# Kernel optimization log

Hardware: AMD Instinct MI355X
Metric: run time of the kernel (lower is better)

## Reference

```python
"""Hybrid decoder layer with parallel head groups (Hymba-style), DEPTH layers.

Per layer:
  h = RMSNorm_pre(x)
  one combined input projection h @ W_in, columns partitioned among head groups:
    group A (chunked gMLP spatial gating, 4 channel groups x 128): u, v
    group B (sliding-window GQA with sinks + T5 relative bias, 4 q heads / 2 kv heads x 64): q, k, v
    group C (cross-attention into 256 memory tokens, 4 heads x 64): q
    SiLU gate path z of the full mixing width (Mamba-style widening)
  y = concat(A, B, C) * silu(z);  x = x + RMSNorm_post(y @ W_out)
Inputs: x (BATCH, SEQ, D_MODEL), mem (BATCH, MEM_LEN, D_MODEL) plus per-layer weights
stacked on a leading DEPTH axis and one relative-bias table shared by all layers.
Output: (BATCH, SEQ, D_MODEL).
"""
import jax, jax.numpy as jnp
from jax import lax
import numpy as np

D_MODEL = 1024
BATCH = 16
SEQ = 2048
DEPTH = 1

MEM_LEN = 256
HEAD_DIM = 64
CHUNK = 128
A_GROUPS = 4
A_WIDTH = D_MODEL // 2
A_GROUP_W = A_WIDTH // A_GROUPS
SWA_HEADS = 4
SWA_KV_HEADS = 2
SWA_WIDTH = SWA_HEADS * HEAD_DIM
SWA_KV_WIDTH = SWA_KV_HEADS * HEAD_DIM
WINDOW = 128
MEM_HEADS = 4
MEM_WIDTH = MEM_HEADS * HEAD_DIM
MIX_WIDTH = A_WIDTH + SWA_WIDTH + MEM_WIDTH
IN_WIDTH = 2 * A_WIDTH + SWA_WIDTH + 2 * SWA_KV_WIDTH + MEM_WIDTH + MIX_WIDTH
N_BUCKETS = 32
MAX_DISTANCE = 128
EPS = 1e-6
NEG = -1e30


def rms_norm(x, g):
    xf = x.astype(jnp.float32)
    y = xf * lax.rsqrt(jnp.mean(xf * xf, axis=-1, keepdims=True) + EPS)
    return (y * g.astype(jnp.float32)).astype(x.dtype)


def t5_causal_buckets(dist):
    n = np.maximum(dist, 0)
    max_exact = N_BUCKETS // 2
    large = max_exact + (np.log(np.maximum(n, 1) / max_exact) / np.log(MAX_DISTANCE / max_exact)
                         * (N_BUCKETS - max_exact)).astype(np.int32)
    large = np.minimum(large, N_BUCKETS - 1)
    return np.where(n < max_exact, n, large).astype(np.int32)


def chunked_spatial_gating(u, v, v_g, v_b, w_s, b_s):
    b, s, _ = u.shape
    nc = s // CHUNK
    vg = v.reshape(b, s, A_GROUPS, A_GROUP_W).astype(jnp.float32)
    mu = jnp.mean(vg, axis=-1, keepdims=True)
    var = jnp.mean(jnp.square(vg - mu), axis=-1, keepdims=True)
    vg = (vg - mu) * lax.rsqrt(var + EPS)
    vg = vg * v_g.reshape(A_GROUPS, A_GROUP_W).astype(jnp.float32) + v_b.reshape(A_GROUPS, A_GROUP_W).astype(jnp.float32)
    vc = vg.astype(v.dtype).reshape(b, nc, CHUNK, A_GROUPS, A_GROUP_W)
    causal = jnp.tril(jnp.ones((CHUNK, CHUNK), dtype=w_s.dtype))
    w = w_s * causal[None]
    sv = jnp.einsum('gts,bnsgc->bntgc', w, vc) + b_s.T[None, None, :, :, None]
    return u * sv.reshape(b, s, A_WIDTH)


def sliding_window_attention(q, k, v, sinks, rel_bias):
    b, s, hq, dh = q.shape
    nb = s // CHUNK
    g = hq // SWA_KV_HEADS
    qb = q.reshape(b, nb, CHUNK, SWA_KV_HEADS, g, dh)

    def band(t):
        tb = t.reshape(b, nb, CHUNK, SWA_KV_HEADS, dh)
        prev = jnp.pad(tb, ((0, 0), (1, 0), (0, 0), (0, 0), (0, 0)))[:, :-1]
        return jnp.concatenate([prev, tb], axis=2)

    kb, vb = band(k), band(v)
    logits = jnp.einsum('bnqhgd,bnjhd->bnhgqj', qb, kb).astype(jnp.float32) * (dh ** -0.5)

    qi = np.arange(CHUNK)[:, None]
    kj = np.arange(2 * CHUNK)[None, :]
    dist = qi + CHUNK - kj
    blk = np.arange(nb)[:, None, None]
    valid = (dist >= 0) & (dist < WINDOW) & (blk * CHUNK + kj - CHUNK >= 0)
    buckets = t5_causal_buckets(dist)
    bias = rel_bias.astype(jnp.float32)[buckets]
    bias = jnp.transpose(bias, (2, 0, 1)).reshape(SWA_KV_HEADS, g, CHUNK, 2 * CHUNK)

    logits = jnp.where(valid[None, :, None, None], logits + bias[None, None], NEG)
    sink = sinks.astype(jnp.float32).reshape(1, 1, SWA_KV_HEADS, g, 1, 1)
    m = jnp.maximum(jnp.max(logits, axis=-1, keepdims=True), sink)
    p = jnp.exp(logits - m)
    probs = p / (jnp.sum(p, axis=-1, keepdims=True) + jnp.exp(sink - m))
    out = jnp.einsum('bnhgqj,bnjhd->bnqhgd', probs.astype(v.dtype), vb)
    return out.reshape(b, s, hq * dh)


def memory_cross_attention(q, mem_k, mem_v):
    b, s, h, dh = q.shape
    logits = jnp.einsum('bshd,bmhd->bhsm', q, mem_k).astype(jnp.float32) * (dh ** -0.5)
    probs = jax.nn.softmax(logits, axis=-1)
    out = jnp.einsum('bhsm,bmhd->bshd', probs.astype(mem_v.dtype), mem_v)
    return out.reshape(b, s, h * dh)


def setup_inputs(seed: int = 0) -> dict:
    key = jax.random.key(seed)
    ks = jax.random.split(key, 16)
    f32 = jnp.float32
    x = jax.random.normal(ks[0], (BATCH, SEQ, D_MODEL), f32)
    mem = jax.random.normal(ks[1], (BATCH, MEM_LEN, D_MODEL), f32)
    pre_norm_g = 1.0 + 0.05 * jax.random.normal(ks[2], (DEPTH, D_MODEL), f32)
    post_norm_g = 1.0 + 0.05 * jax.random.normal(ks[3], (DEPTH, D_MODEL), f32)
    mem_norm_g = 1.0 + 0.05 * jax.random.normal(ks[4], (DEPTH, D_MODEL), f32)
    w_in = jax.random.normal(ks[5], (DEPTH, D_MODEL, IN_WIDTH), f32) * D_MODEL ** -0.5
    w_mem_kv = jax.random.normal(ks[6], (DEPTH, D_MODEL, 2 * MEM_WIDTH), f32) * D_MODEL ** -0.5
    v_norm_g = 1.0 + 0.05 * jax.random.normal(ks[7], (DEPTH, A_WIDTH), f32)
    v_norm_b = 0.02 * jax.random.normal(ks[8], (DEPTH, A_WIDTH), f32)
    w_spatial = jax.random.normal(ks[9], (DEPTH, A_GROUPS, CHUNK, CHUNK), f32) * CHUNK ** -0.5
    b_spatial = 1.0 + 0.1 * jax.random.normal(ks[10], (DEPTH, A_GROUPS, CHUNK), f32)
    attn_sinks = 0.5 * jax.random.normal(ks[11], (DEPTH, SWA_HEADS), f32)
    rel_bias = 0.5 * jax.random.normal(ks[12], (N_BUCKETS, SWA_HEADS), f32)
    w_out = jax.random.normal(ks[13], (DEPTH, MIX_WIDTH, D_MODEL), f32) * MIX_WIDTH ** -0.5
    return {"x": x, "mem": mem, "pre_norm_g": pre_norm_g, "post_norm_g": post_norm_g,
            "mem_norm_g": mem_norm_g, "w_in": w_in, "w_mem_kv": w_mem_kv,
            "v_norm_g": v_norm_g, "v_norm_b": v_norm_b, "w_spatial": w_spatial,
            "b_spatial": b_spatial, "attn_sinks": attn_sinks, "rel_bias": rel_bias,
            "w_out": w_out}


def reference(x, mem, pre_norm_g, post_norm_g, mem_norm_g, w_in, w_mem_kv, v_norm_g, v_norm_b,
              w_spatial, b_spatial, attn_sinks, rel_bias, w_out):
    b, s, _ = x.shape
    m_len = mem.shape[1]
    split_at = np.cumsum([A_WIDTH, A_WIDTH, SWA_WIDTH, SWA_KV_WIDTH, SWA_KV_WIDTH, MEM_WIDTH]).tolist()
    for layer in range(DEPTH):
        h = rms_norm(x, pre_norm_g[layer])
        proj = h @ w_in[layer]
        a_u, a_v, sq, sk, sv, mq, z = jnp.split(proj, split_at, axis=-1)

        y_a = chunked_spatial_gating(jax.nn.gelu(a_u), jax.nn.gelu(a_v), v_norm_g[layer],
                                     v_norm_b[layer], w_spatial[layer], b_spatial[layer])

        y_b = sliding_window_attention(sq.reshape(b, s, SWA_HEADS, HEAD_DIM),
                                       sk.reshape(b, s, SWA_KV_HEADS, HEAD_DIM),
                                       sv.reshape(b, s, SWA_KV_HEADS, HEAD_DIM),
                                       attn_sinks[layer], rel_bias)

        mkv = rms_norm(mem, mem_norm_g[layer]) @ w_mem_kv[layer]
        mk, mv = jnp.split(mkv, 2, axis=-1)
        y_c = memory_cross_attention(mq.reshape(b, s, MEM_HEADS, HEAD_DIM),
                                     mk.reshape(b, m_len, MEM_HEADS, HEAD_DIM),
                                     mv.reshape(b, m_len, MEM_HEADS, HEAD_DIM))

        y = jnp.concatenate([y_a, y_b, y_c], axis=-1) * jax.nn.silu(z)
        x = x + rms_norm(y @ w_out[layer], post_norm_g[layer])
    return x
```

## Files before the change

kernel.hip:

```cpp
#include <hip/hip_runtime.h>
#include <cstdio>
#include <cstdint>

namespace pg8 {
#define PG8_LAS __attribute__((address_space(3)))
typedef unsigned short bf16_t;
typedef short bf16x8 __attribute__((ext_vector_type(8)));
typedef float f32x4 __attribute__((ext_vector_type(4)));
typedef unsigned u32x4 __attribute__((ext_vector_type(4)));
constexpr int BM = 256, BK = 64, HALF = 128, HTB = HALF * BK * 2, STAGE_BYTES = 8 * HTB, NXCD = 8, WGM = 8;

__host__ __device__ __forceinline__ int lds_byte(int r, int c) { const int st = (r >> 4) * 2 + (c >> 5), rr = r & 15, cc = c & 31, ob = rr * 64 + cc * 2; return st * 1024 + (ob ^ (((ob >> 9) & 1) << 5)); }
__host__ __device__ __forceinline__ void stage_rc(int b, int& R, int& C) { const int st = b / 1024, sb = b % 1024, swz = sb ^ (((sb >> 9) & 1) << 5); R = (st >> 1) * 16 + swz / 64; C = (st & 1) * 32 + (swz % 64) / 2; }
__host__ __device__ __forceinline__ int perm32(int rho) { const int n = rho >> 4, i = rho & 15; return 8 * (i >> 2) + 4 * n + (i & 3); }

struct Unit { int pm, pn; };
struct Gemm { const bf16_t* A; const bf16_t* Bt; int M, N, K; };

struct StaticOrder {
    int nM, nN, nwg, G, c, wgm;
    __host__ __device__ void init(int M, int N, int G_, int c_, int wgm_ = WGM) { nM = M / BM; nN = N / BM; nwg = nM * nN; G = G_; c = c_; wgm = wgm_; }
    __host__ __device__ void map(int wgid, Unit& u) const {
        { const int q = nwg / NXCD, r = nwg % NXCD, xcd = wgid % NXCD, off = wgid / NXCD; wgid = (xcd < r ? xcd * (q + 1) : r * (q + 1) + (xcd - r) * q) + off; }
        const int nig = wgm * nN, gid = wgid / nig, fm = gid * wgm, gsz = (nM - fm) < wgm ? (nM - fm) : wgm;
        u.pm = fm + ((wgid % nig) % gsz); u.pn = (wgid % nig) / gsz;
    }
    __host__ __device__ bool next(int i, Unit& u) const { const long L = (long)i * G + c; if (L >= nwg) return false; map((int)L, u); return true; }
    __device__ __forceinline__ void a_ready(const Unit&) const {}
    __device__ __forceinline__ void done(const Unit&) const {}
};
struct MergedOrder {
    StaticOrder S; int eM, eN, ePm0;
    __host__ __device__ bool next(int i, Unit& u) const {
        const int G = S.G, c = S.c, nfull = S.nwg / G, rem = S.nwg - nfull * G, nx = eM * eN;
        if (nfull < 1 || rem + 2 * nx > G) {
            if (S.next(i, u)) return true;
            const long L = (long)i * G + c - S.nwg; if (L >= (long)nx) return false;
            u.pm = ePm0 + (int)(L / eN); u.pn = S.nN + (int)(L % eN); return true;
        }
        if (c >= rem && c < rem + nx) {
            if (i < nfull - 1) return S.next(i, u);
            if (i > nfull - 1) return false;
            const int e = c - rem; u.pm = ePm0 + e / eN; u.pn = S.nN + e % eN; return true;
        }
        if (c >= rem + nx && c < rem + 2 * nx) {
            if (i < nfull) return S.next(i, u);
            if (i > nfull) return false;
            S.map((nfull - 1) * G + (c - nx), u); return true;
        }
        return S.next(i, u);
    }
    __device__ __forceinline__ void a_ready(const Unit&) const {}
    __device__ __forceinline__ void done(const Unit&) const {}
};

__device__ __forceinline__ unsigned cvt_pk_bf16(float lo, float hi) { unsigned r; asm volatile("v_cvt_pk_bf16_f32 %0, %1, %2" : "=v"(r) : "v"(lo), "v"(hi)); return r; }

template <class Epi, class Sched, bool ALIGN_EPI = false, bool SP2 = false>
__device__ __forceinline__ void gemm_phase(PG8_LAS unsigned char* lds, const Gemm g, const Sched& S, const Epi& E) {
    const int tid = threadIdx.x, wid = __builtin_amdgcn_readfirstlane(tid >> 6), lane = tid & 63, wr = wid >> 2, wc = wid & 3, fr = lane & 15, fq = lane >> 4;
    const int K = g.K, nt = K / BK;
    unsigned voffA[2], voffB[2];
#pragma unroll
    for (int i = 0; i < 2; ++i) { int R, C; stage_rc(tid * 16 + i * 8192, R, C); const int Rb = Epi::PERM ? ((R & ~31) + perm32(R & 31)) : R;
        voffA[i] = (unsigned)(R * K + C) * 2u; voffB[i] = (unsigned)(Rb * K + C) * 2u; }
    const size_t kstep = (size_t)(BK * 2);
    const size_t hstep = (size_t)HALF * K * 2;
    const size_t tstep = 2 * hstep;
    const unsigned ldsw = (unsigned)wid * 1024u;
    const int aoff = lds_byte(wr * 64 + fr, fq * 8), boff = lds_byte(wc * 32 + fr, fq * 8);
#define PG8_SA(b, h) (((b) * 2 + (h)) * HTB)
#define PG8_SB(b, h) ((4 + (b) * 2 + (h)) * HTB)
#define PG8_STAGE(bufoff, gbase, voff) do { _Pragma("unroll") for (int _i = 0; _i < 2; ++_i) \
        __builtin_amdgcn_global_load_lds((const unsigned*)((const char*)(gbase) + (voff)[_i]), (PG8_LAS unsigned*)(lds + (bufoff) + ldsw + _i * 8192), 16, 0, 0); } while (0)
#define PG8_LDA(dst, b, h) do { _Pragma("unroll") for (int m = 0; m < 4; ++m) _Pragma("unroll") for (int k = 0; k < 2; ++k) dst[m][k] = *(const PG8_LAS bf16x8*)(lds + PG8_SA(b, h) + aoff + m * 2048 + k * 1024); } while (0)
#define PG8_LDB(dst, b, h) do { _Pragma("unroll") for (int n = 0; n < 2; ++n) _Pragma("unroll") for (int k = 0; k < 2; ++k) dst[n][k] = *(const PG8_LAS bf16x8*)(lds + PG8_SB(b, h) + boff + n * 2048 + k * 1024); } while (0)
#define PG8_MMA(ai, bj, At, Bt) do { __builtin_amdgcn_s_setprio(1); _Pragma("unroll") for (int m = 0; m < 4; ++m) _Pragma("unroll") for (int n = 0; n < 2; ++n) _Pragma("unroll") for (int k = 0; k < 2; ++k) \
        acc[ai][bj][m][n] = __builtin_amdgcn_mfma_f32_16x16x32_bf16(Bt[n][k], At[m][k], acc[ai][bj][m][n], 0, 0, 0); __builtin_amdgcn_s_setprio(0); } while (0)
#define PG8_WAIT_V(n) asm volatile("s_waitcnt vmcnt(" #n ")" ::: "memory")
#define PG8_WAIT_L(n) asm volatile("s_waitcnt lgkmcnt(" #n ")" ::: "memory")
#define PG8_BAR __builtin_amdgcn_s_barrier()
#define PG8_SCHED __builtin_amdgcn_sched_barrier(0)
    Unit cur, nxt; int ui = 0;
    if (!S.next(0, cur)) return;
    f32x4 acc[2][2][4][2];
#pragma unroll
    for (int a = 0; a < 2; ++a)
#pragma unroll
        for (int b = 0; b < 2; ++b)
#pragma unroll
            for (int m = 0; m < 4; ++m)
#pragma unroll
                for (int n = 0; n < 2; ++n) acc[a][b][m][n] = (f32x4){0.f, 0.f, 0.f, 0.f};
    bf16x8 At[4][2], B0[2][2], B1[2][2];
    const char* cA = (const char*)g.A + (size_t)cur.pm * tstep; const char* cB = (const char*)g.Bt + (size_t)cur.pn * tstep;
    S.a_ready(cur);
    if constexpr (SP2) {
        PG8_STAGE(PG8_SB(0, 0), cB, voffB); PG8_STAGE(PG8_SB(0, 1), cB + hstep, voffB); PG8_STAGE(PG8_SA(0, 0), cA, voffA); PG8_STAGE(PG8_SA(0, 1), cA + hstep, voffA);
        if (wr == 1) PG8_BAR;
        PG8_WAIT_V(2); PG8_BAR;
        PG8_STAGE(PG8_SB(1, 0), cB + kstep, voffB); PG8_STAGE(PG8_SA(1, 0), cA + kstep, voffA); PG8_STAGE(PG8_SB(1, 1), cB + hstep + kstep, voffB);
        PG8_WAIT_V(6); PG8_BAR;
    } else {
        PG8_STAGE(PG8_SB(0, 0), cB, voffB); PG8_STAGE(PG8_SA(0, 0), cA, voffA); PG8_STAGE(PG8_SB(0, 1), cB + hstep, voffB); PG8_STAGE(PG8_SA(0, 1), cA + hstep, voffA);
        if (wr == 1) PG8_BAR;
        PG8_WAIT_V(4); PG8_BAR;
        PG8_STAGE(PG8_SB(1, 0), cB + kstep, voffB); PG8_STAGE(PG8_SA(1, 0), cA + kstep, voffA); PG8_STAGE(PG8_SB(1, 1), cB + hstep + kstep, voffB);
        PG8_WAIT_V(6); PG8_BAR;
    }
    for (;;) {
        const bool has_next = S.next(ui + 1, nxt);
// ... 156 lines not shown
    asm volatile("s_waitcnt vmcnt(0)" ::: "memory");
    __syncthreads();
    if (threadIdx.x == 0) {
        unsigned* bar = b.bar;
        __builtin_amdgcn_s_waitcnt(0);
        unsigned nloc = b.st[0], nx = b.st[1];
        if (nloc == 0u) { xcd_barrier_complete(bar, b.x, b.n, nloc, nx); b.st[0] = nloc; b.st[1] = nx; }
        const unsigned old = xb_add(&bar[XB_XSUB(b.x)], 1u);
        const unsigned gen = old / nloc;
        if (old + 1u == (gen + 1u) * nloc) {
            __builtin_amdgcn_fence(__ATOMIC_RELEASE, "agent");
            asm volatile("s_waitcnt vmcnt(0)" ::: "memory");
            const unsigned og = xb_add(&bar[XB_TOP], 1u);
            const unsigned tg = og / nx;
            if (og + 1u == (tg + 1u) * nx) xb_add(&bar[XB_TOPGEN], 1u);
            else XB_SPIN(xb_ld(&bar[XB_TOPGEN]) == tg, bar);
            __builtin_amdgcn_fence(__ATOMIC_ACQUIRE, "agent");
            xb_add(&bar[XB_XGEN(b.x)], 1u);
            asm volatile("s_waitcnt vmcnt(0)" ::: "memory");
        } else {
            XB_SPIN(xb_ld(&bar[XB_XGEN(b.x)]) == gen, bar);
            __builtin_amdgcn_fence(__ATOMIC_ACQUIRE, "agent");
            asm volatile("s_waitcnt vmcnt(0)" ::: "memory");
        }
    }
    __syncthreads();
}

struct Args {
    const float *x, *mem, *g_pre, *g_post, *g_mem, *w_in, *w_mkv, *vg, *vb, *wsp, *bsp, *sinks, *relb, *w_out;
    float* out; unsigned char* ws;
};

__device__ __forceinline__ void p0_transpose_item(const float* W, int K, int N, bf16_t* WT, int row_off, LAS float* scr, int item, int lane) {
    const int nblk = N / 32, kb = item / nblk, nb = item % nblk, k0 = 64 * kb, n0 = 32 * nb;
    float wv[32];
#pragma unroll
    for (int i = 0; i < 32; ++i) wv[i] = W[(size_t)(k0 + 2 * i + (lane >> 5)) * N + n0 + (lane & 31)];
#pragma unroll
    for (int i = 0; i < 32; ++i) scr[(2 * i + (lane >> 5)) * 33 + (lane & 31)] = wv[i];
    LDS_WAIT(); asm volatile("" ::: "memory");
    const int c = lane & 7;
#pragma unroll
    for (int j = 0; j < 4; ++j) { const int n = (lane >> 3) + 8 * j; const LAS float* s = scr + (8 * c) * 33 + n;
        v4u o; o.x = pk2(s[0 * 33], s[1 * 33]); o.y = pk2(s[2 * 33], s[3 * 33]); o.z = pk2(s[4 * 33], s[5 * 33]); o.w = pk2(s[6 * 33], s[7 * 33]);
        *(GAS v4u*)(WT + (size_t)(row_off + n0 + n) * K + k0 + 8 * c) = o; }
    LDS_WAIT(); asm volatile("" ::: "memory");
}
template <int NB> __device__ __forceinline__ void rms_rows_to_bf16(const float* src, const float* g, bf16_t* dst, int m0, int m1, int step, int lane) {
    if (m0 >= m1) return;
    const int mlast = m0 + ((m1 - 1 - m0) / step) * step;
    const GAS f32x4* gr = (const GAS f32x4*)g + lane;
    f32x4 gg[4];
#pragma unroll
    for (int j = 0; j < 4; ++j) gg[j] = gr[64 * j];
    f32x4 v[NB][4], nx[NB][4];
#pragma unroll
    for (int i = 0; i < NB; ++i) { const int mr = m0 + i * step < mlast ? m0 + i * step : mlast; const GAS f32x4* xr = (const GAS f32x4*)(src + (size_t)mr * D_MODEL) + lane;
#pragma unroll
        for (int j = 0; j < 4; ++j) v[i][j] = __builtin_nontemporal_load(&xr[64 * j]); }
    for (int m = m0; m < m1; m += NB * step) {
#pragma unroll
        for (int i = 0; i < NB; ++i) { const int mn = m + (NB + i) * step, mr = mn < mlast ? mn : mlast; const GAS f32x4* xr = (const GAS f32x4*)(src + (size_t)mr * D_MODEL) + lane;
#pragma unroll
            for (int j = 0; j < 4; ++j) nx[i][j] = __builtin_nontemporal_load(&xr[64 * j]); }
#pragma unroll
        for (int i = 0; i < NB; ++i) {
            const int mi = m + i * step;
            float s = 0.f;
#pragma unroll
            for (int j = 0; j < 4; ++j) s += (v[i][j].x * v[i][j].x + v[i][j].y * v[i][j].y) + (v[i][j].z * v[i][j].z + v[i][j].w * v[i][j].w);
            const float r = rsqrtf(wave_sum(s) * (1.f / D_MODEL) + EPS);
            if (mi < m1) {
                GAS v2u* o8 = (GAS v2u*)(dst + (size_t)mi * D_MODEL) + lane;
#pragma unroll
                for (int j = 0; j < 4; ++j) { v2u w; w.x = pk2(v[i][j].x * r * gg[j].x, v[i][j].y * r * gg[j].y); w.y = pk2(v[i][j].z * r * gg[j].z, v[i][j].w * r * gg[j].w); o8[64 * j] = w; }
            }
        }
#pragma unroll
        for (int i = 0; i < NB; ++i)
#pragma unroll
            for (int j = 0; j < 4; ++j) v[i][j] = nx[i][j];
    }
}

struct EpiProj {
    static constexpr bool PERM = true;
    bf16_t* PROJ; bf16_t* MKV; int pm_base, mem_pm0, mem_b0;
    template <int ACT> __device__ __forceinline__ void tile(const pg8::f32x4 (&acc)[2][2][4][2], bf16_t* b0, bf16_t* b1, int pitch) const {
#pragma unroll
        for (int ai = 0; ai < 2; ++ai)
#pragma unroll
            for (int m = 0; m < 4; ++m) { const size_t ro = (size_t)(ai * 128 + m * 16) * pitch;
#pragma unroll
                for (int bj = 0; bj < 2; ++bj) { f32x2 p[4];
#pragma unroll
                    for (int e = 0; e < 2; ++e) { p[e] = (f32x2){acc[ai][bj][m][0][2 * e], acc[ai][bj][m][0][2 * e + 1]}; p[2 + e] = (f32x2){acc[ai][bj][m][1][2 * e], acc[ai][bj][m][1][2 * e + 1]}; }
#pragma unroll
                    for (int e = 0; e < 4; ++e) { if (ACT == 1) p[e] = gelu_tanh_pk(p[e]); else if (ACT == 2) p[e] = p[e] * QSCALE; else if (ACT == 3) p[e] = silu_pk(p[e]); }
                    pg8::u32x4 w; w.x = pg8::cvt_pk_bf16(p[0].x, p[0].y); w.y = pg8::cvt_pk_bf16(p[1].x, p[1].y); w.z = pg8::cvt_pk_bf16(p[2].x, p[2].y); w.w = pg8::cvt_pk_bf16(p[3].x, p[3].y);
                    *(pg8::u32x4*)((bj ? b1 : b0) + ro) = w; } }
    }
    __device__ __forceinline__ void operator()(const pg8::f32x4 (&acc)[2][2][4][2], const pg8::Unit& u, int wr, int wc, int fr, int fq) const {
        const int c128 = wc * 32 + 8 * fq, c64 = (wc & 1) * 32 + 8 * fq, k64 = wc >> 1;
        if (u.pn < 11) {
            const size_t row = (size_t)(pm_base + u.pm) * 256 + wr * 64 + fr;
            if (u.pn < 4) {
                bf16_t* base = PROJ + (u.pn < 2 ? PU_OFF : PV_OFF) + (size_t)(2 * (u.pn & 1)) * MT * 128 + row * 128 + c128;
                tile<1>(acc, base, base + MT * 128, 128);
            } else if (u.pn == 4 || u.pn == 6) {
                bf16_t* base = PROJ + (u.pn == 4 ? PQ_OFF : PMQ_OFF) + (size_t)k64 * MT * 64 + row * 64 + c64;
                tile<2>(acc, base, base + 2 * MT * 64, 64);
            } else if (u.pn == 5) {
                bf16_t* base = PROJ + PK_OFF + (size_t)k64 * MT * 64 + row * 64 + c64;
                tile<0>(acc, base, base + (PVV_OFF - PK_OFF), 64);
            } else {
                bf16_t* base = PROJ + PZ_OFF + (size_t)(4 * (u.pn - 7) + k64) * MT * 64 + row * 64 + c64;
                tile<3>(acc, base, base + 2 * MT * 64, 64);
            }
        } else {
            const int b = mem_b0 + (u.pm - mem_pm0); const size_t key = (size_t)wr * 64 + fr;
            bf16_t* base = MKV + (u.pn - 11) * MV_OFF + ((size_t)(b * 4 + k64) * MEM_LEN + key) * 64 + c64;
            tile<0>(acc, base, base + (size_t)2 * MEM_LEN * 64, 64);
        }
    }
};
struct EpiOut {
    static constexpr bool PERM = true;
    bf16_t* O; float* SSP; int pm_base;
    __device__ __forceinline__ void operator()(const pg8::f32x4 (&acc)[2][2][4][2], const pg8::Unit& u, int wr, int wc, int fr, int fq) const {
        const int row0 = (pm_base + u.pm) * 256 + wr * 64 + fr, col0 = u.pn * 256 + wc * 32 + 8 * fq;
#pragma unroll
        for (int ai = 0; ai < 2; ++ai)
#pragma unroll
            for (int m = 0; m < 4; ++m) { const int row = row0 + ai * 128 + m * 16; bf16_t* rowp = O + (size_t)row * D_MODEL + col0; float ss = 0.f;
#pragma unroll
                for (int bj = 0; bj < 2; ++bj) { const pg8::f32x4 v0 = acc[ai][bj][m][0], v1 = acc[ai][bj][m][1];
                    ss += (v0[0] * v0[0] + v0[1] * v0[1]) + (v0[2] * v0[2] + v0[3] * v0[3]) + (v1[0] * v1[0] + v1[1] * v1[1]) + (v1[2] * v1[2] + v1[3] * v1[3]);
                    pg8::u32x4 w; w.x = pg8::cvt_pk_bf16(v0[0], v0[1]); w.y = pg8::cvt_pk_bf16(v0[2], v0[3]); w.z = pg8::cvt_pk_bf16(v1[0], v1[1]); w.w = pg8::cvt_pk_bf16(v1[2], v1[3]);
                    *(pg8::u32x4*)(rowp + bj * 128) = w; }
                ss += __shfl_xor(ss, 16); ss += __shfl_xor(ss, 32);
                if (fq == 0) SSP[(size_t)row * 16 + u.pn * 4 + wc] = ss; }
    }
};

__device__ __forceinline__ int t5_bucket(int n) {
    if (n < 16) return n;
    int l = 16 + (int)(__logf((float)n * (1.f / 16.f)) * (16.f / 2.0794415416798357f));
    return l < 31 ? l : 31;
}

namespace mix {
typedef short bf16x8 __attribute__((ext_vector_type(8)));
typedef short s16x4 __attribute__((ext_vector_type(4)));
typedef float f32x16 __attribute__((ext_vector_type(16)));
typedef unsigned u32x4 __attribute__((ext_vector_type(4))); typedef unsigned u32x2 __attribute__((ext_vector_type(2)));
typedef float f32x2_t __attribute__((ext_vector_type(2))); typedef __bf16 bf16x2_t __attribute__((ext_vector_type(2)));
constexpr int L1_OFF = 33280, STG_OFF = 66560, STG_WAVE = 8192, BIAS_OFF = 132096  , WSF_OFF = 136192, BSP_OFF = 138752  , VGB_OFF = 140800  ;
constexpr int SWA_VSTR = 256 * 64 + 64;
constexpr int X_KH = 16384, X_VH = 16512, X_VSTR = 128 * 64 + 64;
constexpr int G_GRP = 16640, G_CSTR = 64 * 64 + 64;

__device__ __forceinline__ int crow(int r, int hi) { return (r & 3) + 8 * (r >> 2) + 4 * hi; }
__device__ __forceinline__ s16x4 vtr(const LAS unsigned char* p) { return __builtin_bit_cast(s16x4, __builtin_amdgcn_ds_read_tr16_b64_v4i16((LAS s16x4*)p)); }
__device__ __forceinline__ unsigned cvtpk(float lo, float hi) { f32x2_t v = {lo, hi}; bf16x2_t b = __builtin_convertvector(v, bf16x2_t); return __builtin_bit_cast(unsigned, b); }
__device__ __forceinline__ u32x4 mul8(u32x4 a, u32x4 b) { u32x4 r;
#pragma unroll
    for (int e = 0; e < 4; ++e) r[e] = cvtpk(bflo(a[e]) * bflo(b[e]), bfhi(a[e]) * bfhi(b[e]));
    return r; }
__device__ __forceinline__ u32x4 mul8x3(u32x4 a, u32x4 b, u32x4 c) { u32x4 r;
#pragma unroll
    for (int e = 0; e < 4; ++e) r[e] = cvtpk(bflo(a[e]) * bflo(b[e]) * bflo(c[e]), bfhi(a[e]) * bfhi(b[e]) * bfhi(c[e]));
    return r; }

__device__ __forceinline__ f32x16 qk_block(const LAS unsigned char* Kt, int key0, const bf16x8 (&qf)[4], int r32, int hi, f32x16 s) {
    const int key = key0 + r32, sw = (key >> 1) & 7; const LAS unsigned char* kr = Kt + key * 128;
#pragma unroll
    for (int d0 = 0; d0 < 4; ++d0) { const bf16x8 kf = *(const LAS bf16x8*)(kr + (((2 * d0 + hi) ^ sw) << 4)); s = __builtin_amdgcn_mfma_f32_32x32x16_bf16(kf, qf[d0], s, 0, 0, 0); }
    return s;
}
__device__ __forceinline__ void pv_block(f32x16 (&o)[2], const f32x16& p, const LAS unsigned char* Vt, int vstr, int key0, int lane) {
    const LAS unsigned char* vb = Vt + (key0 + 4 * (lane >> 5) + ((lane >> 2) & 3)) * 64 + ((lane >> 4) & 1) * 32 + (lane & 3) * 8;
#pragma unroll
    for (int s = 0; s < 2; ++s) {
        u32x4 pw; pw[0] = cvtpk(p[8 * s + 0], p[8 * s + 1]); pw[1] = cvtpk(p[8 * s + 2], p[8 * s + 3]); pw[2] = cvtpk(p[8 * s + 4], p[8 * s + 5]); pw[3] = cvtpk(p[8 * s + 6], p[8 * s + 7]);
        const bf16x8 pa = __builtin_bit_cast(bf16x8, pw);
#pragma unroll
        for (int dblk = 0; dblk < 2; ++dblk) {
            const s16x4 lo = vtr(vb + dblk * vstr + s * 1024), hi4 = vtr(vb + dblk * vstr + s * 1024 + 512);
            const bf16x8 vf = {lo[0], lo[1], lo[2], lo[3], hi4[0], hi4[1], hi4[2], hi4[3]};
            o[dblk] = __builtin_amdgcn_mfma_f32_32x32x16_bf16(vf, pa, o[dblk], 0, 0, 0);
        }
    }
}
struct TileSrc { const bf16_t* p; long s_hi; };
__device__ __forceinline__ void load_half(u32x4 (&r)[4], const TileSrc t, int tid) {
    const bf16_t* p = t.p + (long)tid * 8;
#pragma unroll
    for (int it = 0; it < 4; ++it) r[it] = *(const u32x4*)(p + (it >> 1) * t.s_hi + (it & 1) * 4096);
}
__device__ __forceinline__ void write_k(const u32x4 (&r)[4], LAS unsigned char* L, bool zero_lo, int tid) {
    const int ch = tid & 7, kl = tid >> 3; LAS unsigned char* d = L + kl * 128 + ((ch ^ ((kl >> 1) & 7)) << 4);
    const unsigned keep = zero_lo ? 0u : 0xffffffffu;
#pragma unroll
    for (int it = 0; it < 4; ++it) { u32x4 v = r[it]; if (it < 2) { v[0] &= keep; v[1] &= keep; v[2] &= keep; v[3] &= keep; } *(LAS u32x4*)(d + it * 8192) = v; }
// ... 8 lines not shown
    const int ch = tid & 7, kl = tid >> 3; LAS unsigned char* d = L + (ch >> 2) * X_VSTR + kl * 64 + (ch & 3) * 16;
#pragma unroll
    for (int it = 0; it < 4; ++it) *(LAS u32x4*)(d + (it >> 1) * X_VH + (it & 1) * 4096) = r[it];
}
template <int CTRL> __device__ __forceinline__ float dpp_f(float v) { return __builtin_bit_cast(float, __builtin_amdgcn_update_dpp(0, __builtin_bit_cast(int, v), CTRL, 0xf, 0xf, false)); }
__device__ __forceinline__ float row16_sum(float v) {
    v += dpp_f<0xB1>(v); v += dpp_f<0x4E>(v); v += dpp_f<0x141>(v); v += dpp_f<0x140>(v);
    return v;
}
__device__ __forceinline__ void write_g(const u32x4 (&r)[4], LAS unsigned char* L, const LAS float* vgb, int gp, int tid) {
    const int ch = tid & 15;
#pragma unroll
    for (int it = 0; it < 4; ++it) { const int gl = it >> 1, srow = (it & 1) * 32 + (tid >> 4), g = 2 * gp + gl;
        float v[8];
#pragma unroll
        for (int e = 0; e < 4; ++e) { v[2 * e] = bflo(r[it][e]); v[2 * e + 1] = bfhi(r[it][e]); }
        const float mu = row16_sum(((v[0] + v[1]) + (v[2] + v[3])) + ((v[4] + v[5]) + (v[6] + v[7]))) * (1.f / 128.f); float sq = 0.f;
#pragma unroll
        for (int e = 0; e < 8; ++e) { v[e] -= mu; sq += v[e] * v[e]; }
        const float rs = rsqrtf(row16_sum(sq) * (1.f / 128.f) + EPS);
        const LAS f32x4* gq = (const LAS f32x4*)(vgb + g * 128 + ch * 8); const LAS f32x4* bq = (const LAS f32x4*)(vgb + 512 + g * 128 + ch * 8);
        const f32x4 g0 = gq[0], g1 = gq[1], b0 = bq[0], b1 = bq[1];
        u32x4 w;
        w[0] = cvtpk(v[0] * rs * g0[0] + b0[0], v[1] * rs * g0[1] + b0[1]); w[1] = cvtpk(v[2] * rs * g0[2] + b0[2], v[3] * rs * g0[3] + b0[3]);
        w[2] = cvtpk(v[4] * rs * g1[0] + b1[0], v[5] * rs * g1[1] + b1[1]); w[3] = cvtpk(v[6] * rs * g1[2] + b1[2], v[7] * rs * g1[3] + b1[3]);
        *(LAS u32x4*)(L + gl * G_GRP + (ch >> 2) * G_CSTR + srow * 64 + (ch & 3) * 16) = w; }
}
__device__ __forceinline__ void attn_out(const f32x16 (&o)[2], float rinv, LAS unsigned char* stg, const u32x4 (&zv)[4], bf16_t* yrow0, int lane) {
    const int r32 = lane & 31, hi = lane >> 5;
    LAS unsigned char* wr = stg + r32 * 128 + hi * 8; const int sw = (r32 >> 1) & 7;
#pragma unroll
    for (int dblk = 0; dblk < 2; ++dblk)
#pragma unroll
        for (int rq = 0; rq < 4; ++rq) { u32x2 w; w[0] = cvtpk(o[dblk][4 * rq] * rinv, o[dblk][4 * rq + 1] * rinv); w[1] = cvtpk(o[dblk][4 * rq + 2] * rinv, o[dblk][4 * rq + 3] * rinv);
            *(LAS u32x2*)(wr + (((dblk * 4 + rq) ^ sw) << 4)) = w; }
    LDS_WAIT();
#pragma unroll
    for (int i = 0; i < 4; ++i) { const int row = i * 8 + (lane >> 3), ch = lane & 7;
        const u32x4 v = *(const LAS u32x4*)(stg + row * 128 + ((ch ^ ((row >> 1) & 7)) << 4));
        *(u32x4*)(yrow0 + (size_t)row * D_MODEL + ch * 8) = mul8(v, zv[i]); }
    LDS_WAIT();
}
__device__ __forceinline__ void load_z4(u32x4 (&zv)[4], const bf16_t* zrow0, int lane) {
#pragma unroll
    for (int i = 0; i < 4; ++i) zv[i] = __builtin_nontemporal_load((const u32x4*)(zrow0 + (size_t)(i * 8 + (lane >> 3)) * 64 + (lane & 7) * 8));
}
__device__ __forceinline__ void load_q4(bf16x8 (&q)[4], const bf16_t* qp) {
#pragma unroll
    for (int d0 = 0; d0 < 4; ++d0) q[d0] = *(const bf16x8*)(qp + 16 * d0);
}

__device__ __forceinline__ void mix_unit(int unit, LAS unsigned char* lds, const bf16_t* __restrict__ PROJ, const bf16_t* __restrict__ MKV, const bf16_t* __restrict__ WSP, bf16_t* __restrict__ Y, int tid, int wave) {
    const int b = unit >> 4, n = unit & 15, rb = wave & 3, wh = wave >> 2;
    const size_t row0 = (size_t)b * SEQ + (size_t)n * CHUNK;
    const size_t wrow0 = row0 + 32 * rb;
    LAS unsigned char* const L0 = lds; LAS unsigned char* const L1 = lds + L1_OFF;
    LAS unsigned char* stg = lds + STG_OFF + wave * STG_WAVE;
    const LAS float* btab = (const LAS float*)(lds + BIAS_OFF);
    const LAS float* bstab = (const LAS float*)(lds + BSP_OFF);
    const LAS float* vgb = (const LAS float*)(lds + VGB_OFF);
    const int tid_in = tid;
    const bool first = (n == 0);
#define MIX_BAR() asm volatile("s_waitcnt lgkmcnt(0)\n\ts_barrier" ::: "memory")
#define MIX_LANES() int tid = tid_in; asm volatile("" : "+v"(tid)); const int lane = tid & 63, r32 = lane & 31, hi = lane >> 5; const size_t qoff = (wrow0 + r32) * 64 + 8 * hi;
    auto tile_src = [&](int j) -> TileSrc {
        TileSrc t; j = j > 15 ? 15 : j;
        if (j < 4) { t.p = PROJ + ((j & 1) ? PVV_OFF : PK_OFF) + (size_t)(j >> 1) * MT * 64 + ((long)row0 - 128) * 64; t.s_hi = 8192; }
// ... 102 lines not shown
          for (int i = 0; i < 8; ++i) { const size_t row = wrow0 + i * 4 + (lane >> 4); const int ch = lane & 15;
              uv[i] = __builtin_nontemporal_load((const u32x4*)(PROJ + PU_OFF + (size_t)g * MT * 128 + row * 128 + ch * 8));
              zv[i] = __builtin_nontemporal_load((const u32x4*)(PROJ + PZ_OFF + (size_t)(2 * g + (ch >> 3)) * MT * 64 + row * 64 + (ch & 7) * 8)); }
          load_half(R1, tile_src(j + 3), tid);
          const LAS unsigned char* tb = L0 + wh * G_GRP + (8 * hi + ((lane >> 2) & 3)) * 64 + ((lane >> 4) & 1) * 32 + (lane & 3) * 8;
#pragma unroll
          for (int ks = 0; ks < 4; ++ks) if (ks < nks) {
#pragma unroll
              for (int cb = 0; cb < 4; ++cb) {
                  const s16x4 lo = vtr(tb + cb * G_CSTR + ks * 1024), hi4 = vtr(tb + cb * G_CSTR + ks * 1024 + 256);
                  const bf16x8 bfv = {lo[0], lo[1], lo[2], lo[3], hi4[0], hi4[1], hi4[2], hi4[3]};
                  acc[cb] = __builtin_amdgcn_mfma_f32_32x32x16_bf16(bfv, af[ks], acc[cb], 0, 0, 0);
              }
          } }
        { MIX_LANES(); (void)qoff;
          MIX_BAR();
          if (gp == 0) write_g(R0, L0, vgb, 1, tid);
          load_half(R0, tile_src(j + 4), tid);
          const LAS unsigned char* tb = L1 + wh * G_GRP + (8 * hi + ((lane >> 2) & 3)) * 64 + ((lane >> 4) & 1) * 32 + (lane & 3) * 8;
#pragma unroll
          for (int ks = 4; ks < 8; ++ks) if (ks < nks) {
#pragma unroll
              for (int cb = 0; cb < 4; ++cb) {
                  const s16x4 lo = vtr(tb + cb * G_CSTR + (ks - 4) * 1024), hi4 = vtr(tb + cb * G_CSTR + (ks - 4) * 1024 + 256);
                  const bf16x8 bfv = {lo[0], lo[1], lo[2], lo[3], hi4[0], hi4[1], hi4[2], hi4[3]};
                  acc[cb] = __builtin_amdgcn_mfma_f32_32x32x16_bf16(bfv, af[ks], acc[cb], 0, 0, 0);
              }
          }
          const float bs = bstab[g * 128 + 32 * rb + r32];
          LAS unsigned char* wr = stg + r32 * 256 + hi * 8; const int sw = r32 & 15;
#pragma unroll
          for (int cb = 0; cb < 4; ++cb)
#pragma unroll
              for (int rq = 0; rq < 4; ++rq) { u32x2 w; w[0] = cvtpk(acc[cb][4 * rq] + bs, acc[cb][4 * rq + 1] + bs); w[1] = cvtpk(acc[cb][4 * rq + 2] + bs, acc[cb][4 * rq + 3] + bs);
                  *(LAS u32x2*)(wr + (((cb * 4 + rq) ^ sw) << 4)) = w; }
          LDS_WAIT();
#pragma unroll
          for (int i = 0; i < 8; ++i) { const int row = i * 4 + (lane >> 4), ch = lane & 15;
              const u32x4 sv = *(const LAS u32x4*)(stg + row * 256 + ((ch ^ (row & 15)) << 4));
              *(u32x4*)(Y + (wrow0 + row) * D_MODEL + g * 128 + ch * 8) = mul8x3(sv, uv[i], zv[i]); }
          LDS_WAIT(); }
    }
    { MIX_BAR(); }
#undef MIX_LANES
#undef MIX_BAR
}
}

__global__ void __launch_bounds__(NWAVES * 64, 2) hymba_fwd(Args args) {
    extern __shared__ __attribute__((aligned(16))) unsigned char lds_raw[];
    LAS unsigned char* lds = (LAS unsigned char*)lds_raw;
    volatile LAS unsigned* MISC = (volatile LAS unsigned*)(lds + MISC_OFF);
    const int tid = threadIdx.x, lane = tid & 63, wave = __builtin_amdgcn_readfirstlane(tid >> 6);
    const int G = gridDim.x; const int bx = blockIdx.x; const int vcu = (G % 8 == 0) ? (bx % 8) * (G / 8) + bx / 8 : bx;
    unsigned char* ws = args.ws;
    unsigned* ctl = (unsigned*)(ws + WS_CTL);
    bf16_t* WIN_T = (bf16_t*)(ws + WS_WIN); bf16_t* WOUT_T = (bf16_t*)(ws + WS_WOUT); bf16_t* WSP = (bf16_t*)(ws + WS_WSP); float* SSP = (float*)(ws + WS_SSP);
    bf16_t* XN = (bf16_t*)(ws + WS_XN); bf16_t* PROJ = (bf16_t*)(ws + WS_PROJ); bf16_t* MKV = (bf16_t*)(ws + WS_MKV); bf16_t* Y = (bf16_t*)(ws + WS_Y); bf16_t* O = (bf16_t*)(ws + WS_O);
    for (int u = tid; u < (LDS_BYTES - LDSCTL_OFF) / 4; u += NWAVES * 64) ((LAS unsigned*)(lds + LDSCTL_OFF))[u] = 0u;
    __syncthreads();
    const int NG = (G == 256) ? 2 : 1, Gg = G / NG, grp = bx / Gg, cg = bx - grp * Gg;
    const int vcug = (Gg % 8 == 0) ? (cg % 8) * (Gg / 8) + cg / 8 : cg;
    const int MH = M_TOK / NG, MMH = M_MEM / NG, row_base = grp * MH, pm_base = row_base / 256;
    XcdBarrier barG = xcd_barrier_post(ctl + CW_BAR, MISC + 8, (unsigned)G);
    XcdBarrier barH = barG;
    if (NG == 2) barH = xcd_barrier_post(ctl + CW_BAR + (1 + grp) * XCD_BAR_WORDS, MISC + 10, (unsigned)Gg);
    const int gw = vcu * NWAVES + wave, NGW = G * NWAVES, gwg = vcug * NWAVES + wave, NGWg = Gg * NWAVES;

    {
        rms_rows_to_bf16<4>(args.x, args.g_pre, XN, gw, MH, NGW, lane);
        rms_rows_to_bf16<2>(args.mem, args.g_mem, XN + (size_t)M_TOK * D_MODEL, gw, M_MEM, NGW, lane);
        LAS float* scr = (LAS float*)(lds + wave * 16384);
        constexpr int I_IN = (D_MODEL / 64) * (IN_WIDTH / 32), I_MKV = (D_MODEL / 64) * (MKV_W / 32), I_OUT = (D_MODEL / 64) * (D_MODEL / 32);
        for (int it = NGW - 1 - gw; it < I_IN + I_MKV + I_OUT; it += NGW) {
            int r = it;
            if (r < I_IN) { p0_transpose_item(args.w_in, D_MODEL, IN_WIDTH, WIN_T, 0, scr, r, lane); continue; } r -= I_IN;
            if (r < I_MKV) { p0_transpose_item(args.w_mkv, D_MODEL, MKV_W, WIN_T, IN_WIDTH, scr, r, lane); continue; } r -= I_MKV;
            p0_transpose_item(args.w_out, D_MODEL, D_MODEL, WOUT_T, 0, scr, r, lane);
        }
        for (int e = bx * 512 + tid; e < 4 * 128 * 128; e += G * 512) { const int s = e & 127, t = (e >> 7) & 127; WSP[e] = (bf16_t)f2bf(s <= t ? args.wsp[e] : 0.f); }
        xcd_barrier(barG);
    }
    if (grp == 1) {
        rms_rows_to_bf16<4>(args.x + (size_t)row_base * D_MODEL, args.g_pre, XN + (size_t)row_base * D_MODEL, gwg, MH, NGWg, lane);
        xcd_barrier(barH);
    }
    {
        pg8::Gemm g{XN + (size_t)row_base * D_MODEL, WIN_T, MH, IN_WIDTH + MKV_W, D_MODEL};
        pg8::MergedOrder S; S.S.init(MH, IN_WIDTH, Gg, cg, NG == 2 ? 4 : 8); S.eM = MMH / 256; S.eN = MKV_W / 256; S.ePm0 = (M_TOK + grp * MMH - row_base) / 256;
        EpiProj E{PROJ, MKV, pm_base, S.ePm0, grp * (BATCH / NG)};
        pg8::gemm_phase<EpiProj, pg8::MergedOrder, true, true>(lds, g, S, E);
        xcd_barrier(barH);
    }
    {
        for (int idx = tid; idx < 5 * 192; idx += NWAVES * 64) { const int h = idx / 192, dist = 159 - (idx % 192);
            ((LAS float*)(lds + mix::BIAS_OFF))[idx] = (h < 4 && dist >= 0 && dist < 128) ? args.relb[t5_bucket(dist) * 4 + h] * LOG2E : -INFINITY; }
        if (tid < 4) ((LAS float*)(lds + mix::BIAS_OFF))[5 * 192 + tid] = args.sinks[tid] * LOG2E;
        ((LAS float*)(lds + mix::BSP_OFF))[tid] = args.bsp[tid];
        ((LAS float*)(lds + mix::VGB_OFF))[tid] = args.vg[tid]; ((LAS float*)(lds + mix::VGB_OFF))[512 + tid] = args.vb[tid];
        __syncthreads();
        const int nu = BATCH * (SEQ / CHUNK) / NG;
        for (int u = vcug; u < nu; u += Gg) mix::mix_unit(grp * nu + u, lds, PROJ, MKV, WSP, Y, tid, wave);
        xcd_barrier(barH);
    }
    {
        pg8::Gemm g{Y + (size_t)row_base * D_MODEL, WOUT_T, MH, D_MODEL, D_MODEL};
        pg8::StaticOrder S; S.init(MH, D_MODEL, Gg, cg, NG == 2 ? 4 : 8);
        EpiOut E{O, SSP, pm_base};
        pg8::gemm_phase<EpiOut, pg8::StaticOrder, true, true>(lds, g, S, E);
        xcd_barrier(barH);
    }
// ... 51 lines not shown
```

Before: 409.3 us.

## Switch gating multiplies and output projection to packed fp16 math

Stores the u and z projections, the attention and gMLP outputs, and the transposed W_out in fp16 instead of bf16. The gating products can then use packed half multiplies rather than unpacking to fp32 and re-rounding, and the output GEMM runs fp16 MFMA. This cuts the VALU work in the mixing epilogue. In exchange, fp16 has a narrower range, so large activations or weights could overflow.

```diff
diff --git a/kernel.hip b/kernel.hip
--- a/kernel.hip
+++ b/kernel.hip
@@ -55,6 +55,11 @@
 };
 
 __device__ __forceinline__ unsigned cvt_pk_bf16(float lo, float hi) { unsigned r; asm volatile("v_cvt_pk_bf16_f32 %0, %1, %2" : "=v"(r) : "v"(lo), "v"(hi)); return r; }
+__device__ __forceinline__ unsigned cvt_pk_f16(float lo, float hi) { unsigned r; asm volatile("v_cvt_pk_f16_f32 %0, %1, %2" : "=v"(r) : "v"(lo), "v"(hi)); return r; }
+template <bool F16> __device__ __forceinline__ f32x4 mma16(bf16x8 a, bf16x8 b, f32x4 c) {
+    if constexpr (F16) { typedef _Float16 h16x8 __attribute__((ext_vector_type(8))); return __builtin_amdgcn_mfma_f32_16x16x32_f16(__builtin_bit_cast(h16x8, a), __builtin_bit_cast(h16x8, b), c, 0, 0, 0); }
+    else return __builtin_amdgcn_mfma_f32_16x16x32_bf16(a, b, c, 0, 0, 0);
+}
 
 template <class Epi, class Sched, bool ALIGN_EPI = false, bool SP2 = false>
 __device__ __forceinline__ void gemm_phase(PG8_LAS unsigned char* lds, const Gemm g, const Sched& S, const Epi& E) {
@@ -76,7 +81,7 @@
 #define PG8_LDA(dst, b, h) do { _Pragma("unroll") for (int m = 0; m < 4; ++m) _Pragma("unroll") for (int k = 0; k < 2; ++k) dst[m][k] = *(const PG8_LAS bf16x8*)(lds + PG8_SA(b, h) + aoff + m * 2048 + k * 1024); } while (0)
 #define PG8_LDB(dst, b, h) do { _Pragma("unroll") for (int n = 0; n < 2; ++n) _Pragma("unroll") for (int k = 0; k < 2; ++k) dst[n][k] = *(const PG8_LAS bf16x8*)(lds + PG8_SB(b, h) + boff + n * 2048 + k * 1024); } while (0)
 #define PG8_MMA(ai, bj, At, Bt) do { __builtin_amdgcn_s_setprio(1); _Pragma("unroll") for (int m = 0; m < 4; ++m) _Pragma("unroll") for (int n = 0; n < 2; ++n) _Pragma("unroll") for (int k = 0; k < 2; ++k) \
-        acc[ai][bj][m][n] = __builtin_amdgcn_mfma_f32_16x16x32_bf16(Bt[n][k], At[m][k], acc[ai][bj][m][n], 0, 0, 0); __builtin_amdgcn_s_setprio(0); } while (0)
+        acc[ai][bj][m][n] = mma16<Epi::F16>(Bt[n][k], At[m][k], acc[ai][bj][m][n]); __builtin_amdgcn_s_setprio(0); } while (0)
 #define PG8_WAIT_V(n) asm volatile("s_waitcnt vmcnt(" #n ")" ::: "memory")
 #define PG8_WAIT_L(n) asm volatile("s_waitcnt lgkmcnt(" #n ")" ::: "memory")
 #define PG8_BAR __builtin_amdgcn_s_barrier()
@@ -299,7 +304,7 @@
     float* out; unsigned char* ws;
 };
 
-__device__ __forceinline__ void p0_transpose_item(const float* W, int K, int N, bf16_t* WT, int row_off, LAS float* scr, int item, int lane) {
+template <bool H> __device__ __forceinline__ void p0_transpose_item(const float* W, int K, int N, bf16_t* WT, int row_off, LAS float* scr, int item, int lane) {
     const int nblk = N / 32, kb = item / nblk, nb = item % nblk, k0 = 64 * kb, n0 = 32 * nb;
     float wv[32];
 #pragma unroll
@@ -310,7 +315,9 @@
     const int c = lane & 7;
 #pragma unroll
     for (int j = 0; j < 4; ++j) { const int n = (lane >> 3) + 8 * j; const LAS float* s = scr + (8 * c) * 33 + n;
-        v4u o; o.x = pk2(s[0 * 33], s[1 * 33]); o.y = pk2(s[2 * 33], s[3 * 33]); o.z = pk2(s[4 * 33], s[5 * 33]); o.w = pk2(s[6 * 33], s[7 * 33]);
+        v4u o;
+        if constexpr (H) { o.x = pg8::cvt_pk_f16(s[0 * 33], s[1 * 33]); o.y = pg8::cvt_pk_f16(s[2 * 33], s[3 * 33]); o.z = pg8::cvt_pk_f16(s[4 * 33], s[5 * 33]); o.w = pg8::cvt_pk_f16(s[6 * 33], s[7 * 33]); }
+        else { o.x = pk2(s[0 * 33], s[1 * 33]); o.y = pk2(s[2 * 33], s[3 * 33]); o.z = pk2(s[4 * 33], s[5 * 33]); o.w = pk2(s[6 * 33], s[7 * 33]); }
         *(GAS v4u*)(WT + (size_t)(row_off + n0 + n) * K + k0 + 8 * c) = o; }
     LDS_WAIT(); asm volatile("" ::: "memory");
 }
@@ -352,9 +359,9 @@
 }
 
 struct EpiProj {
-    static constexpr bool PERM = true;
+    static constexpr bool PERM = true, F16 = false;
     bf16_t* PROJ; bf16_t* MKV; int pm_base, mem_pm0, mem_b0;
-    template <int ACT> __device__ __forceinline__ void tile(const pg8::f32x4 (&acc)[2][2][4][2], bf16_t* b0, bf16_t* b1, int pitch) const {
+    template <int ACT, bool H> __device__ __forceinline__ void tile(const pg8::f32x4 (&acc)[2][2][4][2], bf16_t* b0, bf16_t* b1, int pitch) const {
 #pragma unroll
         for (int ai = 0; ai < 2; ++ai)
 #pragma unroll
@@ -365,7 +372,9 @@
                     for (int e = 0; e < 2; ++e) { p[e] = (f32x2){acc[ai][bj][m][0][2 * e], acc[ai][bj][m][0][2 * e + 1]}; p[2 + e] = (f32x2){acc[ai][bj][m][1][2 * e], acc[ai][bj][m][1][2 * e + 1]}; }
 #pragma unroll
                     for (int e = 0; e < 4; ++e) { if (ACT == 1) p[e] = gelu_tanh_pk(p[e]); else if (ACT == 2) p[e] = p[e] * QSCALE; else if (ACT == 3) p[e] = silu_pk(p[e]); }
-                    pg8::u32x4 w; w.x = pg8::cvt_pk_bf16(p[0].x, p[0].y); w.y = pg8::cvt_pk_bf16(p[1].x, p[1].y); w.z = pg8::cvt_pk_bf16(p[2].x, p[2].y); w.w = pg8::cvt_pk_bf16(p[3].x, p[3].y);
+                    pg8::u32x4 w;
+                    if constexpr (H) { w.x = pg8::cvt_pk_f16(p[0].x, p[0].y); w.y = pg8::cvt_pk_f16(p[1].x, p[1].y); w.z = pg8::cvt_pk_f16(p[2].x, p[2].y); w.w = pg8::cvt_pk_f16(p[3].x, p[3].y); }
+                    else { w.x = pg8::cvt_pk_bf16(p[0].x, p[0].y); w.y = pg8::cvt_pk_bf16(p[1].x, p[1].y); w.z = pg8::cvt_pk_bf16(p[2].x, p[2].y); w.w = pg8::cvt_pk_bf16(p[3].x, p[3].y); }
                     *(pg8::u32x4*)((bj ? b1 : b0) + ro) = w; } }
     }
     __device__ __forceinline__ void operator()(const pg8::f32x4 (&acc)[2][2][4][2], const pg8::Unit& u, int wr, int wc, int fr, int fq) const {
@@ -374,26 +383,26 @@
             const size_t row = (size_t)(pm_base + u.pm) * 256 + wr * 64 + fr;
             if (u.pn < 4) {
                 bf16_t* base = PROJ + (u.pn < 2 ? PU_OFF : PV_OFF) + (size_t)(2 * (u.pn & 1)) * MT * 128 + row * 128 + c128;
-                tile<1>(acc, base, base + MT * 128, 128);
+                if (u.pn < 2) tile<1, true>(acc, base, base + MT * 128, 128); else tile<1, false>(acc, base, base + MT * 128, 128);
             } else if (u.pn == 4 || u.pn == 6) {
                 bf16_t* base = PROJ + (u.pn == 4 ? PQ_OFF : PMQ_OFF) + (size_t)k64 * MT * 64 + row * 64 + c64;
-                tile<2>(acc, base, base + 2 * MT * 64, 64);
+                tile<2, false>(acc, base, base + 2 * MT * 64, 64);
             } else if (u.pn == 5) {
                 bf16_t* base = PROJ + PK_OFF + (size_t)k64 * MT * 64 + row * 64 + c64;
-                tile<0>(acc, base, base + (PVV_OFF - PK_OFF), 64);
+                tile<0, false>(acc, base, base + (PVV_OFF - PK_OFF), 64);
             } else {
                 bf16_t* base = PROJ + PZ_OFF + (size_t)(4 * (u.pn - 7) + k64) * MT * 64 + row * 64 + c64;
-                tile<3>(acc, base, base + 2 * MT * 64, 64);
+                tile<3, true>(acc, base, base + 2 * MT * 64, 64);
             }
         } else {
             const int b = mem_b0 + (u.pm - mem_pm0); const size_t key = (size_t)wr * 64 + fr;
             bf16_t* base = MKV + (u.pn - 11) * MV_OFF + ((size_t)(b * 4 + k64) * MEM_LEN + key) * 64 + c64;
-            tile<0>(acc, base, base + (size_t)2 * MEM_LEN * 64, 64);
+            tile<0, false>(acc, base, base + (size_t)2 * MEM_LEN * 64, 64);
         }
     }
 };
 struct EpiOut {
-    static constexpr bool PERM = true;
+    static constexpr bool PERM = true, F16 = true;
     bf16_t* O; float* SSP; int pm_base;
     __device__ __forceinline__ void operator()(const pg8::f32x4 (&acc)[2][2][4][2], const pg8::Unit& u, int wr, int wc, int fr, int fq) const {
         const int row0 = (pm_base + u.pm) * 256 + wr * 64 + fr, col0 = u.pn * 256 + wc * 32 + 8 * fq;
@@ -431,13 +440,16 @@
 __device__ __forceinline__ int crow(int r, int hi) { return (r & 3) + 8 * (r >> 2) + 4 * hi; }
 __device__ __forceinline__ s16x4 vtr(const LAS unsigned char* p) { return __builtin_bit_cast(s16x4, __builtin_amdgcn_ds_read_tr16_b64_v4i16((LAS s16x4*)p)); }
 __device__ __forceinline__ unsigned cvtpk(float lo, float hi) { f32x2_t v = {lo, hi}; bf16x2_t b = __builtin_convertvector(v, bf16x2_t); return __builtin_bit_cast(unsigned, b); }
+typedef _Float16 h16x2 __attribute__((ext_vector_type(2)));
+__device__ __forceinline__ unsigned cvtpk_h(float lo, float hi) { unsigned r; asm("v_cvt_pk_f16_f32 %0, %1, %2" : "=v"(r) : "v"(lo), "v"(hi)); return r; }
+__device__ __forceinline__ unsigned hmul2(unsigned a, unsigned b) { return __builtin_bit_cast(unsigned, __builtin_bit_cast(h16x2, a) * __builtin_bit_cast(h16x2, b)); }
 __device__ __forceinline__ u32x4 mul8(u32x4 a, u32x4 b) { u32x4 r;
 #pragma unroll
-    for (int e = 0; e < 4; ++e) r[e] = cvtpk(bflo(a[e]) * bflo(b[e]), bfhi(a[e]) * bfhi(b[e]));
+    for (int e = 0; e < 4; ++e) r[e] = hmul2(a[e], b[e]);
     return r; }
 __device__ __forceinline__ u32x4 mul8x3(u32x4 a, u32x4 b, u32x4 c) { u32x4 r;
 #pragma unroll
-    for (int e = 0; e < 4; ++e) r[e] = cvtpk(bflo(a[e]) * bflo(b[e]) * bflo(c[e]), bfhi(a[e]) * bfhi(b[e]) * bfhi(c[e]));
+    for (int e = 0; e < 4; ++e) r[e] = hmul2(hmul2(a[e], b[e]), c[e]);
     return r; }
 
 __device__ __forceinline__ f32x16 qk_block(const LAS unsigned char* Kt, int key0, const bf16x8 (&qf)[4], int r32, int hi, f32x16 s) {
@@ -512,7 +524,7 @@
 #pragma unroll
     for (int dblk = 0; dblk < 2; ++dblk)
 #pragma unroll
-        for (int rq = 0; rq < 4; ++rq) { u32x2 w; w[0] = cvtpk(o[dblk][4 * rq] * rinv, o[dblk][4 * rq + 1] * rinv); w[1] = cvtpk(o[dblk][4 * rq + 2] * rinv, o[dblk][4 * rq + 3] * rinv);
+        for (int rq = 0; rq < 4; ++rq) { u32x2 w; w[0] = cvtpk_h(o[dblk][4 * rq] * rinv, o[dblk][4 * rq + 1] * rinv); w[1] = cvtpk_h(o[dblk][4 * rq + 2] * rinv, o[dblk][4 * rq + 3] * rinv);
             *(LAS u32x2*)(wr + (((dblk * 4 + rq) ^ sw) << 4)) = w; }
     LDS_WAIT();
 #pragma unroll
@@ -681,7 +693,7 @@
 #pragma unroll
           for (int cb = 0; cb < 4; ++cb)
 #pragma unroll
-              for (int rq = 0; rq < 4; ++rq) { u32x2 w; w[0] = cvtpk(acc[cb][4 * rq] + bs, acc[cb][4 * rq + 1] + bs); w[1] = cvtpk(acc[cb][4 * rq + 2] + bs, acc[cb][4 * rq + 3] + bs);
+              for (int rq = 0; rq < 4; ++rq) { u32x2 w; w[0] = cvtpk_h(acc[cb][4 * rq] + bs, acc[cb][4 * rq + 1] + bs); w[1] = cvtpk_h(acc[cb][4 * rq + 2] + bs, acc[cb][4 * rq + 3] + bs);
                   *(LAS u32x2*)(wr + (((cb * 4 + rq) ^ sw) << 4)) = w; }
           LDS_WAIT();
 #pragma unroll
@@ -723,9 +735,9 @@
         constexpr int I_IN = (D_MODEL / 64) * (IN_WIDTH / 32), I_MKV = (D_MODEL / 64) * (MKV_W / 32), I_OUT = (D_MODEL / 64) * (D_MODEL / 32);
         for (int it = NGW - 1 - gw; it < I_IN + I_MKV + I_OUT; it += NGW) {
             int r = it;
-            if (r < I_IN) { p0_transpose_item(args.w_in, D_MODEL, IN_WIDTH, WIN_T, 0, scr, r, lane); continue; } r -= I_IN;
-            if (r < I_MKV) { p0_transpose_item(args.w_mkv, D_MODEL, MKV_W, WIN_T, IN_WIDTH, scr, r, lane); continue; } r -= I_MKV;
-            p0_transpose_item(args.w_out, D_MODEL, D_MODEL, WOUT_T, 0, scr, r, lane);
+            if (r < I_IN) { p0_transpose_item<false>(args.w_in, D_MODEL, IN_WIDTH, WIN_T, 0, scr, r, lane); continue; } r -= I_IN;
+            if (r < I_MKV) { p0_transpose_item<false>(args.w_mkv, D_MODEL, MKV_W, WIN_T, IN_WIDTH, scr, r, lane); continue; } r -= I_MKV;
+            p0_transpose_item<true>(args.w_out, D_MODEL, D_MODEL, WOUT_T, 0, scr, r, lane);
         }
         for (int e = bx * 512 + tid; e < 4 * 128 * 128; e += G * 512) { const int s = e & 127, t = (e >> 7) & 127; WSP[e] = (bf16_t)f2bf(s <= t ? args.wsp[e] : 0.f); }
         xcd_barrier(barG);
```

Result: no change. 410.0 us, median of 2 (+0.2%).
